# Optimization experiments

Hardware: AMD Instinct MI355X
Metric: run time of the kernel (lower is better)

## Reference

```python
"""One inference step of a 1-layer hybrid streaming encoder (Hymba-style parallel head groups).

Layer: h += W_out[ rms(conv group) | rms(attn group) ] over one combined in-projection of rms(h);
       h += squared-ReLU MLP(rms(h)); final RMSNorm.
Conv group: y = B * dwconv3(C * U) (causal, width 3).
Attn group: chunk-causal sliding-window GQA (8 q heads, 2 kv heads, hd 64). A query in chunk c sees
  chunks c-2..c (window 128 = two whole past chunks plus its own chunk) plus the 16 pinned meta-token
  rows. It uses learned per-head sinks and a shared T5 relative-position bias (32 buckets).
16 learned meta tokens are prepended to each new stream (positions 0..15) and dropped from y_prompt.

Inputs:
  x_prompt (BATCH, SEQ, D_MODEL), x_sample (DEC_BATCH, DEC_SEQ, D_MODEL)
  cache_k / cache_v        (DEPTH, DEC_BATCH, min(WINDOW, PAST_LEN), N_KV_HEADS, HEAD_DIM)
  cache_meta_k / _meta_v   (DEPTH, DEC_BATCH, N_META, N_KV_HEADS, HEAD_DIM)
  state_conv               (DEPTH, DEC_BATCH, CONV_W-1, CONV_DIM)   last conv-input rows
  weights (see setup_inputs)
Outputs (tuple):
  y_prompt       (BATCH, SEQ, D_MODEL)
  y_sample       (DEC_BATCH, DEC_SEQ, D_MODEL)
  p_k, p_v       (DEPTH, BATCH, min(WINDOW, SEQ), N_KV_HEADS, HEAD_DIM)   prompt window rows
  p_meta_k, p_meta_v (DEPTH, BATCH, N_META, N_KV_HEADS, HEAD_DIM)       pinned meta rows
  p_conv         (DEPTH, BATCH, CONV_W-1, CONV_DIM)
  s_k, s_v       (DEPTH, DEC_BATCH, DEC_SEQ, N_KV_HEADS, HEAD_DIM)       new rows of the sample
  s_conv         (DEPTH, DEC_BATCH, CONV_W-1, CONV_DIM)
"""
import math
import jax, jax.numpy as jnp
from jax import lax

D_MODEL = 1024
BATCH = 8
SEQ = 8192
DEPTH = 1
DEC_BATCH = 16
DEC_SEQ = 32
PAST_LEN = 4096

CHUNK = 64
N_META = 16
CONV_DIM = D_MODEL // 2
CONV_W = 3
N_HEADS = 8
N_KV_HEADS = 2
HEAD_DIM = 64
GROUP = N_HEADS // N_KV_HEADS
Q_DIM = N_HEADS * HEAD_DIM
KV_DIM = N_KV_HEADS * HEAD_DIM
MIX_DIM = CONV_DIM + Q_DIM
IN_DIM = 3 * CONV_DIM + Q_DIM + 2 * KV_DIM
WINDOW = 128
WIN_CHUNKS = WINDOW // CHUNK
N_BUCKETS = 32
MAX_DISTANCE = 128
D_FF = 4 * D_MODEL
EPS = 1e-6
SPLITS = [CONV_DIM, 2 * CONV_DIM, 3 * CONV_DIM, 3 * CONV_DIM + Q_DIM, 3 * CONV_DIM + Q_DIM + KV_DIM]


def rms_norm(x, g):
    xf = x.astype(jnp.float32)
    y = xf * lax.rsqrt(jnp.mean(xf * xf, axis=-1, keepdims=True) + EPS)
    return (y * g.astype(jnp.float32)).astype(x.dtype)


def t5_bucket(rp):
    nb = N_BUCKETS // 2
    max_exact = nb // 2
    ret = jnp.where(rp > 0, nb, 0)
    n = jnp.abs(rp)
    nf = jnp.maximum(n, 1).astype(jnp.float32)
    large = max_exact + (jnp.log(nf / max_exact) / math.log(MAX_DISTANCE / max_exact) * (nb - max_exact)).astype(jnp.int32)
    large = jnp.minimum(large, nb - 1)
    return ret + jnp.where(n < max_exact, n, large)


def rel_bias(table, q_pos, k_pos):
    b = table[t5_bucket(k_pos - q_pos)]
    b = jnp.moveaxis(b, -1, -3)
    return b.reshape(b.shape[:-3] + (N_KV_HEADS, GROUP) + b.shape[-2:]).astype(jnp.float32)


def sink_attention(q, k, v, bias, sinks, mask=None):
    s = jnp.einsum("...qhgd,...khd->...hgqk", q.astype(jnp.float32), k.astype(jnp.float32)) * (HEAD_DIM ** -0.5) + bias
    if mask is not None:
        s = jnp.where(mask, s, -jnp.inf)
    sink = sinks.astype(jnp.float32).reshape(N_KV_HEADS, GROUP, 1, 1)
    m = jnp.maximum(jnp.max(s, axis=-1, keepdims=True), sink)
    p = jnp.exp(s - m)
    denom = jnp.sum(p, axis=-1, keepdims=True) + jnp.exp(sink - m)
    o = jnp.einsum("...hgqk,...khd->...qhgd", p / denom, v.astype(jnp.float32))
    return o.astype(q.dtype)


def causal_conv(up, w, length):
    y = up[:, 0:length] * w[0]
    for j in range(1, CONV_W):
        y = y + up[:, j:j + length] * w[j]
    return y


def in_projection(xn, w_in):
    return jnp.split(xn @ w_in, SPLITS, axis=-1)


def prompt_mixer(xn, w_in, conv_w, sinks, table):
    bsz, L, _ = xn.shape
    b, c, u, q, k, v = in_projection(xn, w_in)
    uc = c * u
    up = jnp.pad(uc, ((0, 0), (CONV_W - 1, 0), (0, 0)))
    y_conv = b * causal_conv(up, conv_w, L)
    conv_state = uc[:, L - (CONV_W - 1):]
    q = q.reshape(bsz, L, N_KV_HEADS, GROUP, HEAD_DIM)
    k = k.reshape(bsz, L, N_KV_HEADS, HEAD_DIM)
    v = v.reshape(bsz, L, N_KV_HEADS, HEAD_DIM)
    km, vm = k[:, :N_META], v[:, :N_META]
    pm = jnp.arange(N_META, dtype=jnp.int32)
    o_meta = sink_attention(q[:, :N_META], km, vm, rel_bias(table, pm[:, None], pm[None, :]), sinks)
    S = L - N_META
    nc = S // CHUNK
    qf = q[:, N_META:].reshape(bsz, nc, CHUNK, N_KV_HEADS, GROUP, HEAD_DIM)

    def band(t):
        tp = jnp.pad(t, ((0, 0), (WIN_CHUNKS * CHUNK, 0), (0, 0), (0, 0)))
        tp = tp.reshape(bsz, nc + WIN_CHUNKS, CHUNK, N_KV_HEADS, HEAD_DIM)
        return jnp.concatenate([tp[:, j:j + nc] for j in range(WIN_CHUNKS + 1)], axis=2)

    def with_meta(tm, t):
        tmb = jnp.broadcast_to(tm[:, None], (bsz, nc) + tm.shape[1:])
        return jnp.concatenate([tmb, band(t)], axis=2)

    kf = with_meta(km, k[:, N_META:])
    vf = with_meta(vm, v[:, N_META:])
    ci = jnp.arange(nc, dtype=jnp.int32)[:, None, None]
    qi = jnp.arange(CHUNK, dtype=jnp.int32)[None, :, None]
    r = jnp.arange((WIN_CHUNKS + 1) * CHUNK, dtype=jnp.int32)[None, None, :]
    frame_k = ci * CHUNK - WIN_CHUNKS * CHUNK + r
    q_pos = N_META + ci * CHUNK + qi
    k_pos = jnp.concatenate([jnp.broadcast_to(pm[None, None, :], (nc, 1, N_META)), N_META + frame_k], axis=-1)
    valid = jnp.concatenate([jnp.ones((nc, 1, N_META), dtype=bool), frame_k >= 0], axis=-1)
    bias = rel_bias(table, q_pos, k_pos)
    o_f = sink_attention(qf, kf, vf, bias, sinks, valid[:, None, None])
    y_attn = jnp.concatenate([o_meta.reshape(bsz, N_META, Q_DIM), o_f.reshape(bsz, S, Q_DIM)], axis=1)
    n_keep = min(WINDOW, S)
    return y_conv, y_attn, k[:, L - n_keep:], v[:, L - n_keep:], km, vm, conv_state


def sample_mixer(xn, w_in, conv_w, sinks, table, ck, cv, cmk, cmv, conv_state):
    bsz, S, _ = xn.shape
    b, c, u, q, k, v = in_projection(xn, w_in)
    uc = c * u
    up = jnp.concatenate([conv_state.astype(uc.dtype), uc], axis=1)
    y_conv = b * causal_conv(up, conv_w, S)
    new_conv = up[:, S:]
    q = q.reshape(bsz, S, N_KV_HEADS, GROUP, HEAD_DIM)
    k = k.reshape(bsz, S, N_KV_HEADS, HEAD_DIM)
    v = v.reshape(bsz, S, N_KV_HEADS, HEAD_DIM)
    n_win = ck.shape[1]
    k_all = jnp.concatenate([cmk.astype(k.dtype), ck.astype(k.dtype), k], axis=1)
    v_all = jnp.concatenate([cmv.astype(v.dtype), cv.astype(v.dtype), v], axis=1)
    q_pos = N_META + PAST_LEN + jnp.arange(S, dtype=jnp.int32)[:, None]
    k_pos = jnp.concatenate([
        jnp.arange(N_META, dtype=jnp.int32),
        N_META + PAST_LEN - n_win + jnp.arange(n_win, dtype=jnp.int32),
        N_META + PAST_LEN + jnp.arange(S, dtype=jnp.int32)])[None, :]
    o = sink_attention(q, k_all, v_all, rel_bias(table, q_pos, k_pos), sinks)
    return y_conv, o.reshape(bsz, S, Q_DIM), k, v, new_conv


def merge(y_conv, y_attn, g_conv, g_attn, w_out):
    return jnp.concatenate([rms_norm(y_conv, g_conv), rms_norm(y_attn, g_attn)], axis=-1) @ w_out


def sq_relu_mlp(x, w_up, w_down):
    h = jax.nn.relu(x @ w_up)
    return (h * h) @ w_down


def setup_inputs(seed: int = 0) -> dict:
    key = jax.random.key(seed)
    ks = jax.random.split(key, 20)
    n_win = min(WINDOW, PAST_LEN)
    f32 = jnp.float32
    nrm = lambda k, s, sc: jax.random.normal(k, s, f32) * sc
    gain = lambda k, s: 1.0 + 0.02 * jax.random.normal(k, s, f32)
    return {
        "x_prompt": nrm(ks[0], (BATCH, SEQ, D_MODEL), 1.0),
        "x_sample": nrm(ks[1], (DEC_BATCH, DEC_SEQ, D_MODEL), 1.0),
        "cache_k": nrm(ks[2], (DEPTH, DEC_BATCH, n_win, N_KV_HEADS, HEAD_DIM), 1.0),
        "cache_v": nrm(ks[3], (DEPTH, DEC_BATCH, n_win, N_KV_HEADS, HEAD_DIM), 1.0),
        "cache_meta_k": nrm(ks[4], (DEPTH, DEC_BATCH, N_META, N_KV_HEADS, HEAD_DIM), 1.0),
        "cache_meta_v": nrm(ks[5], (DEPTH, DEC_BATCH, N_META, N_KV_HEADS, HEAD_DIM), 1.0),
        "state_conv": nrm(ks[6], (DEPTH, DEC_BATCH, CONV_W - 1, CONV_DIM), 1.0),
        "meta_tokens": nrm(ks[7], (N_META, D_MODEL), 1.0),
        "norm_mix": gain(ks[8], (DEPTH, D_MODEL)),
        "w_in": nrm(ks[9], (DEPTH, D_MODEL, IN_DIM), D_MODEL ** -0.5),
        "conv_w": nrm(ks[10], (DEPTH, CONV_W, CONV_DIM), CONV_W ** -0.5),
        "attn_sinks": nrm(ks[11], (DEPTH, N_HEADS), 0.5),
        "rel_bias_table": nrm(ks[12], (N_BUCKETS, N_HEADS), 0.2),
        "norm_conv_out": gain(ks[13], (DEPTH, CONV_DIM)),
        "norm_attn_out": gain(ks[14], (DEPTH, Q_DIM)),
        "w_out": nrm(ks[15], (DEPTH, MIX_DIM, D_MODEL), MIX_DIM ** -0.5),
        "norm_mlp": gain(ks[16], (DEPTH, D_MODEL)),
        "w_up": nrm(ks[17], (DEPTH, D_MODEL, D_FF), D_MODEL ** -0.5),
        "w_down": nrm(ks[18], (DEPTH, D_FF, D_MODEL), D_FF ** -0.5),
        "norm_final": gain(ks[19], (D_MODEL,)),
    }


def reference(x_prompt, x_sample, cache_k, cache_v, cache_meta_k, cache_meta_v, state_conv, meta_tokens,
              norm_mix, w_in, conv_w, attn_sinks, rel_bias_table, norm_conv_out, norm_attn_out, w_out,
              norm_mlp, w_up, w_down, norm_final):
    bsz = x_prompt.shape[0]
    hp = jnp.concatenate([jnp.broadcast_to(meta_tokens.astype(x_prompt.dtype)[None], (bsz, N_META, D_MODEL)), x_prompt], axis=1)
    hs = x_sample
    pk, pv, pmk, pmv, pc, sk, sv, sc = [], [], [], [], [], [], [], []
    for l in range(DEPTH):
        yc, ya, kw, vw, mk, mv, cs = prompt_mixer(rms_norm(hp, norm_mix[l]), w_in[l], conv_w[l], attn_sinks[l], rel_bias_table)
        hp = hp + merge(yc, ya, norm_conv_out[l], norm_attn_out[l], w_out[l])
        hp = hp + sq_relu_mlp(rms_norm(hp, norm_mlp[l]), w_up[l], w_down[l])
        pk.append(kw); pv.append(vw); pmk.append(mk); pmv.append(mv); pc.append(cs)
        yc, ya, kn, vn, cn = sample_mixer(rms_norm(hs, norm_mix[l]), w_in[l], conv_w[l], attn_sinks[l], rel_bias_table,
                                          cache_k[l], cache_v[l], cache_meta_k[l], cache_meta_v[l], state_conv[l])
        hs = hs + merge(yc, ya, norm_conv_out[l], norm_attn_out[l], w_out[l])
        hs = hs + sq_relu_mlp(rms_norm(hs, norm_mlp[l]), w_up[l], w_down[l])
        sk.append(kn); sv.append(vn); sc.append(cn)
    y_prompt = rms_norm(hp, norm_final)[:, N_META:]
    y_sample = rms_norm(hs, norm_final)
    return (y_prompt, y_sample, jnp.stack(pk), jnp.stack(pv), jnp.stack(pmk), jnp.stack(pmv), jnp.stack(pc),
            jnp.stack(sk), jnp.stack(sv), jnp.stack(sc))
```

## Files before the change

### kernel.hip

```cpp
#include <hip/hip_runtime.h>
#include <cstdio>
#include <cstdint>
namespace pg8 {
#define PG8_LAS __attribute__((address_space(3)))
typedef unsigned short bf16_t;
typedef short bf16x8 __attribute__((ext_vector_type(8)));
typedef float f32x4 __attribute__((ext_vector_type(4)));
typedef unsigned u32x4 __attribute__((ext_vector_type(4)));
constexpr int BM = 256, BK = 64, HALF = 128, HTB = HALF * BK * 2  , STAGE_BYTES = 8 * HTB, NXCD = 8, WGM = 8;

__host__ __device__ __forceinline__ int lds_byte(int r, int c) { const int st = (r >> 4) * 2 + (c >> 5), rr = r & 15, cc = c & 31, ob = rr * 64 + cc * 2; return st * 1024 + (ob ^ (((ob >> 9) & 1) << 5)); }
__host__ __device__ __forceinline__ void stage_rc(int b, int& R, int& C) { const int st = b / 1024, sb = b % 1024, swz = sb ^ (((sb >> 9) & 1) << 5); R = (st >> 1) * 16 + swz / 64; C = (st & 1) * 32 + (swz % 64) / 2; }
__host__ __device__ __forceinline__ int perm32(int rho) { const int n = rho >> 4, i = rho & 15; return 8 * (i >> 2) + 4 * n + (i & 3); }

struct Unit { int pm, pn; };
struct Gemm { const bf16_t* A; const bf16_t* Bt; int M, N, K; };

struct StaticOrder {
    int nM, nN, nwg, G, c;
    __host__ __device__ void init(int M, int N, int G_, int c_) { nM = M / BM; nN = N / BM; nwg = nM * nN; G = G_; c = c_; }
    __host__ __device__ bool next(int i, Unit& u) const {
        const long L = (long)i * G + c; if (L >= nwg) return false;
        int wgid = (int)L; { const int q = nwg / NXCD, r = nwg % NXCD, xcd = wgid % NXCD, off = wgid / NXCD; wgid = (xcd < r ? xcd * (q + 1) : r * (q + 1) + (xcd - r) * q) + off; }
        const int nig = WGM * nN, gid = wgid / nig, fm = gid * WGM, gsz = (nM - fm) < WGM ? (nM - fm) : WGM;
        u.pm = fm + ((wgid % nig) % gsz); u.pn = (wgid % nig) / gsz; return true;
    }
    __device__ __forceinline__ void a_ready(const Unit&) const {}
    __device__ __forceinline__ void done(const Unit&) const {}
};

__device__ __forceinline__ unsigned cvt_pk_bf16(float lo, float hi) { unsigned r; asm volatile("v_cvt_pk_bf16_f32 %0, %1, %2" : "=v"(r) : "v"(lo), "v"(hi)); return r; }
typedef unsigned u32x2 __attribute__((ext_vector_type(2)));
constexpr float RMS_EPS = 1e-6f;

struct EpiProj {
    static constexpr bool PERM = true, AFTER_DRAIN = false;
    bf16_t* O; int ldc;
    __device__ __forceinline__ void operator()(const f32x4 (&acc)[2][2][4][2], const Unit& u, int wr, int wc, int fr, int fq) const {
        const int row0 = u.pm * BM + wr * 64 + fr, col0 = u.pn * BM + wc * 32 + 8 * fq;
#pragma unroll
        for (int ai = 0; ai < 2; ++ai)
#pragma unroll
            for (int m = 0; m < 4; ++m) { bf16_t* rowp = O + (size_t)(row0 + ai * HALF + m * 16) * ldc + col0;
#pragma unroll
                for (int bj = 0; bj < 2; ++bj) { const f32x4 v0 = acc[ai][bj][m][0], v1 = acc[ai][bj][m][1];
                    u32x4 w; w.x = cvt_pk_bf16(v0[0], v0[1]); w.y = cvt_pk_bf16(v0[2], v0[3]); w.z = cvt_pk_bf16(v1[0], v1[1]); w.w = cvt_pk_bf16(v1[2], v1[3]);
                    *(u32x4*)(rowp + bj * HALF) = w; } }
    }
};
struct EpiUp {
    static constexpr bool PERM = true, AFTER_DRAIN = false;
    bf16_t* O; int ldc; const float* ssq;
    __device__ __forceinline__ void operator()(const f32x4 (&acc)[2][2][4][2], const Unit& u, int wr, int wc, int fr, int fq) const {
// ... 16 lines not shown
struct EpiOut {
    static constexpr bool PERM = false, AFTER_DRAIN = false;
    const float* xp; const float* xs; float* out; bf16_t* xn; float* ssq; int nprompt;
    __device__ __forceinline__ void operator()(const f32x4 (&acc)[2][2][4][2], const Unit& u, int wr, int wc, int fr, int fq) const {
        const int col0 = u.pn * BM + wc * 32 + 4 * fq;
#pragma unroll
        for (int ai = 0; ai < 2; ++ai)
#pragma unroll
            for (int m = 0; m < 4; ++m) { const int row = u.pm * BM + ai * HALF + wr * 64 + m * 16 + fr;
                const float* base = (row < nprompt) ? xp + (size_t)row * 1024 : xs + (size_t)(row - nprompt) * 1024;
                float q = 0.f;
#pragma unroll
                for (int bj = 0; bj < 2; ++bj)
#pragma unroll
                    for (int n = 0; n < 2; ++n) { const int c = col0 + bj * HALF + n * 16; const f32x4 h = *(const f32x4*)(base + c) + acc[ai][bj][m][n];
                        *(f32x4*)(out + (size_t)row * 1024 + c) = h; u32x2 w; w.x = cvt_pk_bf16(h[0], h[1]); w.y = cvt_pk_bf16(h[2], h[3]); *(u32x2*)(xn + (size_t)row * 1024 + c) = w;
                        q += (h[0] * h[0] + h[1] * h[1]) + (h[2] * h[2] + h[3] * h[3]); }
                q += __shfl_xor(q, 16); q += __shfl_xor(q, 32);
                if (fq == 0) ssq[(size_t)row * 16 + u.pn * 4 + wc] = q; }
    }
};
struct EpiDown {
    static constexpr bool PERM = false, AFTER_DRAIN = false;
    float* out;
    __device__ __forceinline__ void operator()(const f32x4 (&acc)[2][2][4][2], const Unit& u, int wr, int wc, int fr, int fq) const {
        const int col0 = u.pn * BM + wc * 32 + 4 * fq;
#pragma unroll
        for (int ai = 0; ai < 2; ++ai)
#pragma unroll
            for (int m = 0; m < 4; ++m) { const int row = u.pm * BM + ai * HALF + wr * 64 + m * 16 + fr; float* rowp = out + (size_t)row * 1024 + col0;
#pragma unroll
                for (int bj = 0; bj < 2; ++bj)
#pragma unroll
                    for (int n = 0; n < 2; ++n) { float* p = rowp + bj * HALF + n * 16; *(f32x4*)p = *(const f32x4*)p + acc[ai][bj][m][n]; } }
    }
};

template <class Epi, class Sched, bool ALIGN_EPI = false, bool SP2 = false>
__device__ __forceinline__ void gemm_phase(PG8_LAS unsigned char* lds, const Gemm g, const Sched& S, const Epi& E) {
    int tid_l = threadIdx.x; asm volatile("" : "+v"(tid_l));
    const int tid = tid_l, wid = __builtin_amdgcn_readfirstlane(tid >> 6), lane = tid & 63, wr = wid >> 2, wc = wid & 3, fr = lane & 15, fq = lane >> 4;
    const int K = g.K, nt = K / BK;
    unsigned voffA[2], voffB[2];
#pragma unroll
    for (int i = 0; i < 2; ++i) { int R, C; stage_rc(tid * 16 + i * 8192, R, C); const int Rb = Epi::PERM ? ((R & ~31) + perm32(R & 31)) : R;
        voffA[i] = (unsigned)(R * K + C) * 2u; voffB[i] = (unsigned)(Rb * K + C) * 2u; }
    const size_t kstep = (size_t)(BK * 2);
    const size_t hstep = (size_t)HALF * K * 2;
    const size_t tstep = 2 * hstep;
    const unsigned ldsw = (unsigned)wid * 1024u;
    const int aoff = lds_byte(wr * 64 + fr, fq * 8), boff = lds_byte(wc * 32 + fr, fq * 8);
#define PG8_SA(b, h) (((b) * 2 + (h)) * HTB)
#define PG8_SB(b, h) ((4 + (b) * 2 + (h)) * HTB)
#define PG8_STAGE(bufoff, gbase, voff) do { _Pragma("unroll") for (int _i = 0; _i < 2; ++_i) \
        __builtin_amdgcn_global_load_lds((const unsigned*)((const char*)(gbase) + (voff)[_i]), (PG8_LAS unsigned*)(lds + (bufoff) + ldsw + _i * 8192), 16, 0, 0); } while (0)
#define PG8_LDA(dst, b, h) do { _Pragma("unroll") for (int m = 0; m < 4; ++m) _Pragma("unroll") for (int k = 0; k < 2; ++k) dst[m][k] = *(const PG8_LAS bf16x8*)(lds + PG8_SA(b, h) + aoff + m * 2048 + k * 1024); } while (0)
#define PG8_LDB(dst, b, h) do { _Pragma("unroll") for (int n = 0; n < 2; ++n) _Pragma("unroll") for (int k = 0; k < 2; ++k) dst[n][k] = *(const PG8_LAS bf16x8*)(lds + PG8_SB(b, h) + boff + n * 2048 + k * 1024); } while (0)
#define PG8_MMA(ai, bj, At, Bt) do { __builtin_amdgcn_s_setprio(1); _Pragma("unroll") for (int m = 0; m < 4; ++m) _Pragma("unroll") for (int n = 0; n < 2; ++n) _Pragma("unroll") for (int k = 0; k < 2; ++k) \
        acc[ai][bj][m][n] = __builtin_amdgcn_mfma_f32_16x16x32_bf16(Bt[n][k], At[m][k], acc[ai][bj][m][n], 0, 0, 0); __builtin_amdgcn_s_setprio(0); } while (0)
#define PG8_WAIT_V(n) asm volatile("s_waitcnt vmcnt(" #n ")" ::: "memory")
#define PG8_WAIT_L(n) asm volatile("s_waitcnt lgkmcnt(" #n ")" ::: "memory")
#define PG8_BAR __builtin_amdgcn_s_barrier()
#define PG8_SCHED __builtin_amdgcn_sched_barrier(0)
    Unit cur, nxt; int ui = 0;
    if (!S.next(0, cur)) return;
    f32x4 acc[2][2][4][2];
#pragma unroll
    for (int a = 0; a < 2; ++a)
#pragma unroll
        for (int b = 0; b < 2; ++b)
#pragma unroll
            for (int m = 0; m < 4; ++m)
#pragma unroll
                for (int n = 0; n < 2; ++n) acc[a][b][m][n] = (f32x4){0.f, 0.f, 0.f, 0.f};
    bf16x8 At[4][2], B0[2][2], B1[2][2];
    const char* cA = (const char*)g.A + (size_t)cur.pm * tstep; const char* cB = (const char*)g.Bt + (size_t)cur.pn * tstep;
    S.a_ready(cur);
    if constexpr (SP2) {
        PG8_STAGE(PG8_SB(0, 0), cB, voffB); PG8_STAGE(PG8_SB(0, 1), cB + hstep, voffB); PG8_STAGE(PG8_SA(0, 0), cA, voffA); PG8_STAGE(PG8_SA(0, 1), cA + hstep, voffA);
        if (wr == 1) PG8_BAR;
        PG8_WAIT_V(2); PG8_BAR;
        PG8_STAGE(PG8_SB(1, 0), cB + kstep, voffB); PG8_STAGE(PG8_SA(1, 0), cA + kstep, voffA); PG8_STAGE(PG8_SB(1, 1), cB + hstep + kstep, voffB);
        PG8_WAIT_V(6); PG8_BAR;
    } else {
        PG8_STAGE(PG8_SB(0, 0), cB, voffB); PG8_STAGE(PG8_SA(0, 0), cA, voffA); PG8_STAGE(PG8_SB(0, 1), cB + hstep, voffB); PG8_STAGE(PG8_SA(0, 1), cA + hstep, voffA);
        if (wr == 1) PG8_BAR;
        PG8_WAIT_V(4); PG8_BAR;
        PG8_STAGE(PG8_SB(1, 0), cB + kstep, voffB); PG8_STAGE(PG8_SA(1, 0), cA + kstep, voffA); PG8_STAGE(PG8_SB(1, 1), cB + hstep + kstep, voffB);
        PG8_WAIT_V(6); PG8_BAR;
    }
    for (;;) {
        const bool has_next = S.next(ui + 1, nxt);
        const char* nA = has_next ? (const char*)g.A + (size_t)nxt.pm * tstep : cA; const char* nB = has_next ? (const char*)g.Bt + (size_t)nxt.pn * tstep : cB;
        for (int t = 0; t < nt; t += 2) {
            const bool last = (t == nt - 2);
            const char* a1 = cA + (size_t)(t + 1) * kstep;
            const char* a2 = last ? nA : cA + (size_t)(t + 2) * kstep; const char* b2 = last ? nB : cB + (size_t)(t + 2) * kstep;
            const char* a3 = a2 + kstep; const char* b3 = b2 + kstep;
            if (last && has_next) S.a_ready(nxt);
            if constexpr (SP2) {
            PG8_LDB(B0, 0, 0); PG8_LDB(B1, 0, 1); PG8_SCHED; PG8_LDA(At, 0, 0); PG8_STAGE(PG8_SA(1, 1), a1 + hstep, voffA);
            PG8_WAIT_V(8); PG8_WAIT_L(0); PG8_BAR; PG8_MMA(0, 0, At, B0); PG8_MMA(0, 1, At, B1); PG8_BAR; PG8_SCHED;
            PG8_LDA(At, 0, 1); PG8_STAGE(PG8_SB(0, 0), b2, voffB); PG8_STAGE(PG8_SB(0, 1), b2 + hstep, voffB); PG8_STAGE(PG8_SA(0, 0), a2, voffA);
            PG8_WAIT_V(8); PG8_WAIT_L(0); PG8_BAR; PG8_MMA(1, 0, At, B0); PG8_MMA(1, 1, At, B1); PG8_BAR; PG8_SCHED;
            PG8_LDB(B0, 1, 0); PG8_LDB(B1, 1, 1); PG8_SCHED; PG8_LDA(At, 1, 0); PG8_STAGE(PG8_SA(0, 1), a2 + hstep, voffA);
            PG8_WAIT_V(8); PG8_WAIT_L(0); PG8_BAR; PG8_MMA(0, 0, At, B0); PG8_MMA(0, 1, At, B1); PG8_BAR; PG8_SCHED;
            PG8_LDA(At, 1, 1); PG8_STAGE(PG8_SB(1, 0), b3, voffB); PG8_STAGE(PG8_SB(1, 1), b3 + hstep, voffB); PG8_STAGE(PG8_SA(1, 0), a3, voffA);
            PG8_WAIT_V(8); PG8_WAIT_L(0); PG8_BAR; PG8_MMA(1, 0, At, B0); PG8_MMA(1, 1, At, B1); PG8_BAR; PG8_SCHED;
            } else {
            PG8_LDB(B0, 0, 0); PG8_SCHED; PG8_LDA(At, 0, 0); PG8_STAGE(PG8_SA(1, 1), a1 + hstep, voffA);
            PG8_WAIT_L(8); PG8_BAR; PG8_WAIT_L(0); PG8_MMA(0, 0, At, B0); PG8_BAR; PG8_SCHED;
            PG8_LDB(B1, 0, 1); PG8_STAGE(PG8_SB(0, 0), b2, voffB);
            PG8_BAR; PG8_WAIT_L(0); PG8_MMA(0, 1, At, B1); PG8_BAR;
            PG8_LDA(At, 0, 1); PG8_STAGE(PG8_SA(0, 0), a2, voffA);
            PG8_BAR; PG8_WAIT_L(0); PG8_MMA(1, 0, At, B0); PG8_BAR; PG8_SCHED;
            PG8_STAGE(PG8_SB(0, 1), b2 + hstep, voffB);
// ... 40 lines not shown
}

constexpr int D = 1024, NIN = 2304, FF = 4096;
constexpr int NB = 8, SEQ = 8192, NPROMPT = NB * SEQ;
constexpr int SB = 16, SS = 32, NSAMP = SB * SS;
constexpr int MTOT = NPROMPT + NSAMP;
constexpr int NMETA = 16, CONVD = 512, QD = 512, KVD = 128, HD = 64;
constexpr int COL_B = 0, COL_C = 512, COL_U = 1024, COL_Q = 1536, COL_K = 2048, COL_V = 2176;
constexpr float EPS = 1e-6f;
constexpr float LOG2E = 1.4426950408889634f;
constexpr float C2 = 0.125f * LOG2E;
constexpr size_t O_YP = 0, O_YS = 67108864, O_PK = 67633152, O_PV = 67764224, O_PMK = 67895296, O_PMV = 67911680, O_PC = 67928064, O_SK = 67936256, O_SV = 68001792, O_SC = 68067328, O_END = 68083712;
constexpr size_t MiB = 1u << 20;
constexpr size_t WS_CTL = 0, CTL_ZERO_BYTES = 64 * 1024;
constexpr size_t WS_WIN = 2 * MiB, WS_WOUT = 8 * MiB, WS_WUP = 10 * MiB, WS_WDN = 18 * MiB;
constexpr size_t WS_METAPROJ = 26 * MiB;
constexpr size_t WS_METAKV = 26 * MiB + 256 * 1024;
constexpr size_t WS_SSQ = 27 * MiB;
constexpr size_t WS_XN2 = 32 * MiB;
constexpr size_t WS_XN0 = 161 * MiB;
constexpr size_t WS_PROJ = 290 * MiB;
constexpr size_t WS_MIX = 581 * MiB;
constexpr size_t WS_HID = 161 * MiB;
constexpr size_t WS_END = 710 * MiB;
static_assert(WS_SSQ + (size_t)MTOT * 16 * 4 <= WS_XN2 && WS_XN2 + (size_t)MTOT * D * 2 <= WS_XN0 && WS_XN0 + (size_t)MTOT * D * 2 <= WS_PROJ && WS_PROJ + (size_t)MTOT * NIN * 2 <= WS_MIX && WS_MIX + (size_t)MTOT * D * 2 <= WS_END && WS_HID + (size_t)MTOT * FF * 2 <= WS_END, "ws map");

constexpr int NWAVES = 8, NTHREADS = 512;
constexpr int LDS_BYTES = 147456;
constexpr int LDSCTL_OFF = 131072;

#define LAS __attribute__((address_space(3)))
typedef unsigned short bf16;
typedef unsigned v4u __attribute__((ext_vector_type(4)));
typedef float f32x4 __attribute__((ext_vector_type(4)));

__device__ __forceinline__ unsigned f2bf(float f) { unsigned u = __builtin_bit_cast(unsigned, f); return (u + 0x7fffu + ((u >> 16) & 1u)) >> 16; }
__device__ __forceinline__ unsigned pk2(float lo, float hi) { return f2bf(lo) | (f2bf(hi) << 16); }
__device__ __forceinline__ float bflo(unsigned w) { return __builtin_bit_cast(float, w << 16); }
__device__ __forceinline__ float bfhi(unsigned w) { return __builtin_bit_cast(float, w & 0xffff0000u); }
__device__ __forceinline__ float wave_sum(float v) {
#pragma unroll
    for (int o = 1; o < 64; o <<= 1) v += __shfl_xor(v, o);
    return v;
}

#define XB_TMO      128
#define XB_XCNT(j)  (256  + 64 * (j))
// ... 201 lines not shown
#pragma unroll
    for (int qt = 0; qt < NQT; ++qt) {
        float tot = 0.f;
#pragma unroll
        for (int h2 = 0; h2 < 8; ++h2) tot += SSQX[h2 * 64 + 32 * qt + q];
        const float rstd = 1.0f / sqrtf(tot * (1.f / QD) + EPS);
        bf16* mrow = MIX + (row0 + 32 * qt + q) * D + CONVD + 64 * h;
#pragma unroll
        for (int dt = 0; dt < 2; ++dt)
#pragma unroll
            for (int g4 = 0; g4 < 4; ++g4) { const int d0 = 32 * dt + 8 * g4 + 4 * hh; const f32x4 gv = *(const f32x4*)(g_attn + 64 * h + d0);
                pg8::u32x2 w; w.x = pg8::cvt_pk_bf16(O[qt][dt][4 * g4 + 0] * rstd * gv.x, O[qt][dt][4 * g4 + 1] * rstd * gv.y); w.y = pg8::cvt_pk_bf16(O[qt][dt][4 * g4 + 2] * rstd * gv.z, O[qt][dt][4 * g4 + 3] * rstd * gv.w);
                *(pg8::u32x2*)(mrow + d0) = w; }
    }
}

__global__ void __launch_bounds__(NTHREADS, 2) fwd_kernel(Params p) {
    extern __shared__ __attribute__((aligned(16))) unsigned char lds_raw[];
    LAS unsigned char* lds = (LAS unsigned char*)lds_raw;
    const int tid = threadIdx.x, lane = tid & 63, wave = __builtin_amdgcn_readfirstlane(tid >> 6);
    const int G = gridDim.x, bid = blockIdx.x;
    if (tid < 16) ((LAS unsigned*)(lds + LDSCTL_OFF))[tid] = 0u;
    __syncthreads();
    const XcdBarrier bar = xcd_barrier_post((unsigned*)(p.ws + WS_CTL) + 1024, (volatile LAS unsigned*)(lds + LDSCTL_OFF));
    unsigned char* ws = p.ws;
    const float* x_prompt = p.in[0]; const float* x_sample = p.in[1];
    const float* cache_k = p.in[2]; const float* cache_v = p.in[3]; const float* cache_mk = p.in[4]; const float* cache_mv = p.in[5];
    const float* state_conv = p.in[6]; const float* meta_tokens = p.in[7]; const float* g_mix = p.in[8]; const float* w_in = p.in[9];
    const float* conv_w = p.in[10]; const float* sinks = p.in[11]; const float* rel_table = p.in[12]; const float* g_conv = p.in[13];
    const float* g_attn = p.in[14]; const float* w_out = p.in[15]; const float* g_mlp = p.in[16]; const float* w_up = p.in[17];
    const float* w_down = p.in[18]; const float* g_final = p.in[19];
    float* out = p.out;
    bf16* WinT = (bf16*)(ws + WS_WIN); bf16* WoutT = (bf16*)(ws + WS_WOUT); bf16* WupT = (bf16*)(ws + WS_WUP); bf16* WdnT = (bf16*)(ws + WS_WDN);
    float* METAPROJ = (float*)(ws + WS_METAPROJ); bf16* METAKV = (bf16*)(ws + WS_METAKV); float* SSQ = (float*)(ws + WS_SSQ);
    bf16* XN0 = (bf16*)(ws + WS_XN0); bf16* PROJ = (bf16*)(ws + WS_PROJ); bf16* MIX = (bf16*)(ws + WS_MIX); bf16* XN2 = (bf16*)(ws + WS_XN2); bf16* HID = (bf16*)(ws + WS_HID);

    {
        if (bid < NIN / 64) {
            LAS float* xnT = (LAS float*)lds;
            LAS float* red = (LAS float*)(lds + 65536);
            for (int rr = 0; rr < 2; ++rr) { const int r = 2 * wave + rr; const f32x4* xr = (const f32x4*)(meta_tokens + (size_t)r * D) + lane; const f32x4* gr = (const f32x4*)g_mix + lane;
                f32x4 v[4]; float s = 0.f;
#pragma unroll
                for (int j = 0; j < 4; ++j) { v[j] = xr[64 * j]; s += (v[j].x * v[j].x + v[j].y * v[j].y) + (v[j].z * v[j].z + v[j].w * v[j].w); }
                const float rstd = 1.0f / sqrtf(wave_sum(s) * (1.f / D) + EPS);
#pragma unroll
                for (int j = 0; j < 4; ++j) { const f32x4 gg = gr[64 * j]; const int k = 4 * lane + 256 * j;
                    xnT[(k + 0) * 16 + r] = v[j].x * rstd * gg.x; xnT[(k + 1) * 16 + r] = v[j].y * rstd * gg.y; xnT[(k + 2) * 16 + r] = v[j].z * rstd * gg.z; xnT[(k + 3) * 16 + r] = v[j].w * rstd * gg.w; } }
            __syncthreads();
            const int n = 64 * bid + lane; float acc[16];
#pragma unroll
            for (int r = 0; r < 16; ++r) acc[r] = 0.f;
            for (int k = 128 * wave; k < 128 * wave + 128; ++k) { const float wv = w_in[(size_t)k * NIN + n]; const LAS f32x4* xs = (const LAS f32x4*)(xnT + k * 16);
#pragma unroll
                for (int q = 0; q < 4; ++q) { const f32x4 xv = xs[q]; acc[4 * q + 0] += xv.x * wv; acc[4 * q + 1] += xv.y * wv; acc[4 * q + 2] += xv.z * wv; acc[4 * q + 3] += xv.w * wv; } }
#pragma unroll
            for (int r = 0; r < 16; ++r) red[(wave * 16 + r) * 64 + lane] = acc[r];
            __syncthreads();
            for (int o = tid; o < 1024; o += NTHREADS) { const int r = o >> 6, l = o & 63; float s = 0.f;
#pragma unroll
// ... 4 lines not shown
#pragma unroll
                    for (int b = 0; b < NB; ++b) dst[(size_t)b * NMETA * 128] = s; } }
            __syncthreads();
        }
        LAS float* scr = (LAS float*)(lds + wave * 16384);
        const int gw = bid * NWAVES + wave, NGW = G * NWAVES;
        constexpr int I_IN = (D / 64) * (NIN / 32), I_OUT = (D / 64) * (D / 32), I_UP = (D / 64) * (FF / 32), I_DN = (FF / 64) * (D / 32);
        constexpr int NITEMS = I_IN + I_OUT + I_UP + I_DN;
        for (int it = gw; it < NITEMS; it += NGW) {
            int r = it;
            if (r < I_IN) { p0_transpose_item(w_in, D, NIN, WinT, nullptr, scr, r, lane); continue; } r -= I_IN;
            if (r < I_OUT) { p0_transpose_item(w_out, D, D, WoutT, nullptr, scr, r, lane); continue; } r -= I_OUT;
            if (r < I_UP) { p0_transpose_item(w_up, D, FF, WupT, g_mlp, scr, r, lane); continue; } r -= I_UP;
            p0_transpose_item(w_down, FF, D, WdnT, nullptr, scr, r, lane);
        }
        for (int m = gw; m < MTOT; m += NGW) {
            const float* xrow = (m < NPROMPT) ? x_prompt + (size_t)m * D : x_sample + (size_t)(m - NPROMPT) * D;
            rms_row_to_bf16(xrow, g_mix, XN0 + (size_t)m * D, lane);
        }
    }
    xcd_barrier(bar);

    {
        pg8::Gemm g{XN0, WinT, MTOT, NIN, D}; pg8::StaticOrder S; S.init(MTOT, NIN, G, bid);
        pg8::EpiProj E{PROJ, NIN};
        pg8::gemm_phase<pg8::EpiProj, pg8::StaticOrder, true, true>(lds, g, S, E);
    }
    xcd_barrier(bar);

    {
        LAS unsigned char* KIMG = lds;
        LAS unsigned char* VIMG = lds + 57344;
        LAS float* BREL = (LAS float*)(lds + 114688);
        LAS float* SSQX = (LAS float*)(lds + 114688 + 8192);
        for (int o = tid; o < 8 * 256; o += NTHREADS) { const int h = o >> 8, idx = o & 255; const int rel = idx - 191; BREL[o] = (idx < 255) ? rel_table[t5_bucket(rel) * 8 + h] * LOG2E : 0.f; }
        __syncthreads();
        const int NUNITS = NB * (SEQ / 64) + SB;
        for (int u = bid; u < NUNITS; u += G) {
            const bool isA = u < NB * (SEQ / 64);
            const int b = isA ? u / (SEQ / 64) : u - NB * (SEQ / 64);
            const int c = isA ? u % (SEQ / 64) : 0;
            const int ntok = isA ? 64 : 32, nwin = isA ? 192 : 160, nk = nwin + 16, ntiles = isA ? 7 : 6;
            const size_t row0 = isA ? (size_t)b * SEQ + 64 * c : (size_t)NPROMPT + 32 * b;
            for (int ch = tid; ch < ntiles * 32 * 32; ch += NTHREADS) { const int j = ch >> 5, cc = ch & 31;
                v4u val = (v4u){0u, 0u, 0u, 0u};
                if (j < nk) {
                    if (isA) {
                        if (j < 192) { const int tk = 64 * (c - 2) + j; if (tk >= 0) val = *(const v4u*)(PROJ + ((size_t)b * SEQ + tk) * NIN + COL_K + 8 * cc); }
                        else val = *(const v4u*)(METAKV + (j - 192) * 256 + 8 * cc);
                    } else {
                        const float* src = nullptr;
                        if (j < 128) src = (cc < 16 ? cache_k : cache_v) + ((size_t)b * 128 + j) * 128 + 8 * (cc & 15);
                        else if (j >= 160) src = (cc < 16 ? cache_mk : cache_mv) + ((size_t)b * 16 + (j - 160)) * 128 + 8 * (cc & 15);
// ... 33 lines not shown
                        const size_t row = row0 + t; const v4u bw = *(const v4u*)(PROJ + row * NIN + COL_B + ch);
                        float bv[8] = {bflo(bw.x), bfhi(bw.x), bflo(bw.y), bfhi(bw.y), bflo(bw.z), bfhi(bw.z), bflo(bw.w), bfhi(bw.w)};
                        float y[8]; float ss = 0.f;
#pragma unroll
                        for (int e = 0; e < 8; ++e) { y[e] = bv[e] * (w0[e] * ua[e] + w1[e] * ub[e] + w2[e] * uc[e]); ss += y[e] * y[e]; }
                        const float rstd = 1.0f / sqrtf(wave_sum(ss) * (1.f / CONVD) + EPS);
                        v4u w; w.x = pk2(y[0] * rstd * gc[0], y[1] * rstd * gc[1]); w.y = pk2(y[2] * rstd * gc[2], y[3] * rstd * gc[3]); w.z = pk2(y[4] * rstd * gc[4], y[5] * rstd * gc[5]); w.w = pk2(y[6] * rstd * gc[6], y[7] * rstd * gc[7]);
                        *(v4u*)(MIX + row * D + ch) = w;
                        const int last = isA ? (c == SEQ / 64 - 1 ? 64 : 1 << 30) : 32;
                        if (t >= last - 2) { float* dst = (isA ? out + O_PC + ((size_t)b * 2 + (t - (last - 2))) * CONVD : out + O_SC + ((size_t)b * 2 + (t - (last - 2))) * CONVD) + ch;
#pragma unroll
                            for (int e = 0; e < 8; ++e) dst[e] = uc[e]; }
                    }
#pragma unroll
                    for (int e = 0; e < 8; ++e) { ua[e] = ub[e]; ub[e] = uc[e]; }
                }
            }
            __syncthreads();
        }
    }
    xcd_barrier(bar);

    {
        pg8::Gemm g{MIX, WoutT, MTOT, D, D}; pg8::StaticOrder S; S.init(MTOT, D, G, bid);
        pg8::EpiOut E{x_prompt, x_sample, out, XN2, SSQ, NPROMPT};
        pg8::gemm_phase<pg8::EpiOut, pg8::StaticOrder, true, true>(lds, g, S, E);
    }
    xcd_barrier(bar);

    {
        pg8::Gemm g{XN2, WupT, MTOT, FF, D}; pg8::StaticOrder S; S.init(MTOT, FF, G, bid);
        pg8::EpiUp E{HID, FF, SSQ};
        pg8::gemm_phase<pg8::EpiUp, pg8::StaticOrder, true, true>(lds, g, S, E);
    }
    xcd_barrier(bar);

    {
        pg8::Gemm g{HID, WdnT, MTOT, D, FF}; pg8::StaticOrder S; S.init(MTOT, D, G, bid);
        pg8::EpiDown E{out};
        pg8::gemm_phase<pg8::EpiDown, pg8::StaticOrder, true, true>(lds, g, S, E);
    }
    xcd_barrier(bar);

    {
        const int gw = bid * NWAVES + wave, NGW = G * NWAVES;
        for (int m = gw; m < MTOT; m += NGW) {
            f32x4* xr = (f32x4*)(out + (size_t)m * D) + lane; const f32x4* gr = (const f32x4*)g_final + lane;
            f32x4 v[4]; float s = 0.f;
#pragma unroll
            for (int j = 0; j < 4; ++j) { v[j] = xr[64 * j]; s += (v[j].x * v[j].x + v[j].y * v[j].y) + (v[j].z * v[j].z + v[j].w * v[j].w); }
            const float rstd = 1.0f / sqrtf(wave_sum(s) * (1.f / D) + EPS);
#pragma unroll
            for (int j = 0; j < 4; ++j) { const f32x4 gg = gr[64 * j]; xr[64 * j] = v[j] * rstd * gg; }
        }
    }
}

extern "C" void kernel_launch(void* const* d_in, const int* in_sizes, int n_in, void* d_out, int out_size, void* d_ws, size_t ws_size, hipStream_t stream) {
    static int grid = 0;
    if (grid == 0) {
        if (n_in != 20 || in_sizes[0] != NPROMPT * D || out_size != (int)O_END || ws_size < WS_END) { fprintf(stderr, "kernel_launch: unexpected shapes (n_in %d, in0 %d, out %d, ws %zu)\n", n_in, n_in > 0 ? in_sizes[0] : -1, out_size, ws_size); grid = -1; return; }
        int dev = 0, cus = 0, per_cu = 0;
        if (hipGetDevice(&dev) != hipSuccess || hipDeviceGetAttribute(&cus, hipDeviceAttributeMultiprocessorCount, dev) != hipSuccess) { grid = -1; return; }
        if (hipFuncSetAttribute((const void*)fwd_kernel, hipFuncAttributeMaxDynamicSharedMemorySize, LDS_BYTES) != hipSuccess) { fprintf(stderr, "kernel_launch: hipFuncSetAttribute failed\n"); grid = -1; return; }
        if (hipOccupancyMaxActiveBlocksPerMultiprocessor(&per_cu, (const void*)fwd_kernel, NTHREADS, LDS_BYTES) != hipSuccess || per_cu < 1) { fprintf(stderr, "kernel_launch: occupancy query says %d blocks per CU\n", per_cu); (void)hipGetLastError(); grid = -1; return; }
        grid = cus;
    }
    if (grid < 0) return;
    Params p{};
    for (int i = 0; i < 20; ++i) p.in[i] = (const float*)d_in[i];
    p.out = (float*)d_out; p.ws = (unsigned char*)d_ws;
    if (hipMemsetAsync((char*)d_ws + WS_CTL, 0, CTL_ZERO_BYTES, stream) != hipSuccess) { fprintf(stderr, "kernel_launch: memset failed\n"); return; }
    hipLaunchKernelGGL(fwd_kernel, dim3(grid), dim3(NTHREADS), LDS_BYTES, stream, p);
// ... 4 lines not shown
```

Measured before the change: 2.141 ms.

## Split-K the sample rows of the down-projection and reduce partials in final norm

Adds a PhaseOrder scheduler that hands out full-K tiles for prompt rows and splits the sample-row tiles of the down-projection GEMM into 16 K-slices. The partial sums go to a workspace slab and are added into the residual inside the final RMSNorm pass. The aim is to fill idle workgroups left by the tile-count tail. Kernel arguments are also read straight from the kernarg segment in each phase, likely to lower register pressure. The cost is extra slab traffic, and the hardcoded kernarg offsets are fragile.

Result: faster. 2.063 ms (-3.6%).

```diff
diff --git a/kernel.hip b/kernel.hip
--- a/kernel.hip
+++ b/kernel.hip
@@ -13,13 +13,13 @@
 __host__ __device__ __forceinline__ void stage_rc(int b, int& R, int& C) { const int st = b / 1024, sb = b % 1024, swz = sb ^ (((sb >> 9) & 1) << 5); R = (st >> 1) * 16 + swz / 64; C = (st & 1) * 32 + (swz % 64) / 2; }
 __host__ __device__ __forceinline__ int perm32(int rho) { const int n = rho >> 4, i = rho & 15; return 8 * (i >> 2) + 4 * n + (i & 3); }
 
-struct Unit { int pm, pn; };
+struct Unit { int pm, pn, kofs, nt, ks; };
 struct Gemm { const bf16_t* A; const bf16_t* Bt; int M, N, K; };
 
 struct StaticOrder {
     int nM, nN, nwg, G, c;
-    __host__ __device__ void init(int M, int N, int G_, int c_) { nM = M / BM; nN = N / BM; nwg = nM * nN; G = G_; c = c_; }
-    __host__ __device__ bool next(int i, Unit& u) const {
+    __host__ __device__ __forceinline__ void init(int M, int N, int G_, int c_) { nM = M / BM; nN = N / BM; nwg = nM * nN; G = G_; c = c_; }
+    __host__ __device__ __forceinline__ bool next(int i, Unit& u) const {
         const long L = (long)i * G + c; if (L >= nwg) return false;
         int wgid = (int)L; { const int q = nwg / NXCD, r = nwg % NXCD, xcd = wgid % NXCD, off = wgid / NXCD; wgid = (xcd < r ? xcd * (q + 1) : r * (q + 1) + (xcd - r) * q) + off; }
         const int nig = WGM * nN, gid = wgid / nig, fm = gid * WGM, gsz = (nM - fm) < WGM ? (nM - fm) : WGM;
@@ -29,6 +29,26 @@
     __device__ __forceinline__ void done(const Unit&) const {}
 };
 
+template <int NMP, int NMS, int N, int K, int KSPLIT>
+struct PhaseOrder {
+    static constexpr int nN = N / BM, nwg = NMP * nN, ntfull = K / BK, nextra = NMS * nN * KSPLIT;
+    int G, c;
+    __device__ __forceinline__ void init(int G_, int c_) { G = G_; c = c_; }
+    __device__ __forceinline__ Unit get(int i) const {
+        const int L = i * G + c; Unit u;
+        if (L < nwg) {
+            int wgid = L; { constexpr int q = nwg / NXCD, r = nwg % NXCD; const int xcd = wgid % NXCD, off = wgid / NXCD; wgid = (xcd < r ? xcd * (q + 1) : r * (q + 1) + (xcd - r) * q) + off; }
+            constexpr int nig = WGM * nN; const int gid = wgid / nig, fm = gid * WGM, gsz = (NMP - fm) < WGM ? (NMP - fm) : WGM;
+            u.pm = fm + ((wgid % nig) % gsz); u.pn = (wgid % nig) / gsz; u.kofs = 0; u.nt = ntfull; u.ks = 0;
+        } else {
+            const int e = L - nwg;
+            u.ks = e % KSPLIT; u.pn = (e / KSPLIT) % nN; u.pm = NMP + e / (KSPLIT * nN); u.nt = (e < nextra) ? ntfull / KSPLIT : 0; u.kofs = u.ks * (ntfull / KSPLIT) * BK;
+        }
+        return u;
+    }
+    __device__ __forceinline__ void a_ready(const Unit&) const {}
+    __device__ __forceinline__ void done(const Unit&) const {}
+};
 __device__ __forceinline__ unsigned cvt_pk_bf16(float lo, float hi) { unsigned r; asm volatile("v_cvt_pk_bf16_f32 %0, %1, %2" : "=v"(r) : "v"(lo), "v"(hi)); return r; }
 typedef unsigned u32x2 __attribute__((ext_vector_type(2)));
 constexpr float RMS_EPS = 1e-6f;
@@ -91,17 +111,29 @@
 };
 struct EpiDown {
     static constexpr bool PERM = false, AFTER_DRAIN = false;
-    float* out;
+    float* out; float* slab; int nMp; int nsrows;
     __device__ __forceinline__ void operator()(const f32x4 (&acc)[2][2][4][2], const Unit& u, int wr, int wc, int fr, int fq) const {
         const int col0 = u.pn * BM + wc * 32 + 4 * fq;
-#pragma unroll
-        for (int ai = 0; ai < 2; ++ai)
-#pragma unroll
-            for (int m = 0; m < 4; ++m) { const int row = u.pm * BM + ai * HALF + wr * 64 + m * 16 + fr; float* rowp = out + (size_t)row * 1024 + col0;
-#pragma unroll
-                for (int bj = 0; bj < 2; ++bj)
-#pragma unroll
-                    for (int n = 0; n < 2; ++n) { float* p = rowp + bj * HALF + n * 16; *(f32x4*)p = *(const f32x4*)p + acc[ai][bj][m][n]; } }
+        if (u.pm < nMp) {
+#pragma unroll
+            for (int ai = 0; ai < 2; ++ai)
+#pragma unroll
+                for (int m = 0; m < 4; ++m) { const int row = u.pm * BM + ai * HALF + wr * 64 + m * 16 + fr; float* rowp = out + (size_t)row * 1024 + col0;
+#pragma unroll
+                    for (int bj = 0; bj < 2; ++bj)
+#pragma unroll
+                        for (int n = 0; n < 2; ++n) { float* p = rowp + bj * HALF + n * 16; *(f32x4*)p = *(const f32x4*)p + acc[ai][bj][m][n]; } }
+        } else {
+            float* sl = slab + (size_t)u.ks * nsrows * 1024;
+#pragma unroll
+            for (int ai = 0; ai < 2; ++ai)
+#pragma unroll
+                for (int m = 0; m < 4; ++m) { const int row = (u.pm - nMp) * BM + ai * HALF + wr * 64 + m * 16 + fr; float* rowp = sl + (size_t)row * 1024 + col0;
+#pragma unroll
+                    for (int bj = 0; bj < 2; ++bj)
+#pragma unroll
+                        for (int n = 0; n < 2; ++n) *(f32x4*)(rowp + bj * HALF + n * 16) = acc[ai][bj][m][n]; }
+        }
     }
 };
 
@@ -109,7 +141,7 @@
 __device__ __forceinline__ void gemm_phase(PG8_LAS unsigned char* lds, const Gemm g, const Sched& S, const Epi& E) {
     int tid_l = threadIdx.x; asm volatile("" : "+v"(tid_l));
     const int tid = tid_l, wid = __builtin_amdgcn_readfirstlane(tid >> 6), lane = tid & 63, wr = wid >> 2, wc = wid & 3, fr = lane & 15, fq = lane >> 4;
-    const int K = g.K, nt = K / BK;
+    const int K = g.K;
     unsigned voffA[2], voffB[2];
 #pragma unroll
     for (int i = 0; i < 2; ++i) { int R, C; stage_rc(tid * 16 + i * 8192, R, C); const int Rb = Epi::PERM ? ((R & ~31) + perm32(R & 31)) : R;
@@ -131,8 +163,8 @@
 #define PG8_WAIT_L(n) asm volatile("s_waitcnt lgkmcnt(" #n ")" ::: "memory")
 #define PG8_BAR __builtin_amdgcn_s_barrier()
 #define PG8_SCHED __builtin_amdgcn_sched_barrier(0)
-    Unit cur, nxt; int ui = 0;
-    if (!S.next(0, cur)) return;
+    Unit cur = S.get(0), nxt; int ui = 0;
+    if (cur.nt == 0) return;
     f32x4 acc[2][2][4][2];
 #pragma unroll
     for (int a = 0; a < 2; ++a)
@@ -143,7 +175,7 @@
 #pragma unroll
                 for (int n = 0; n < 2; ++n) acc[a][b][m][n] = (f32x4){0.f, 0.f, 0.f, 0.f};
     bf16x8 At[4][2], B0[2][2], B1[2][2];
-    const char* cA = (const char*)g.A + (size_t)cur.pm * tstep; const char* cB = (const char*)g.Bt + (size_t)cur.pn * tstep;
+    const char* cA = (const char*)g.A + (size_t)cur.pm * tstep + (size_t)cur.kofs * 2; const char* cB = (const char*)g.Bt + (size_t)cur.pn * tstep + (size_t)cur.kofs * 2;
     S.a_ready(cur);
     if constexpr (SP2) {
         PG8_STAGE(PG8_SB(0, 0), cB, voffB); PG8_STAGE(PG8_SB(0, 1), cB + hstep, voffB); PG8_STAGE(PG8_SA(0, 0), cA, voffA); PG8_STAGE(PG8_SA(0, 1), cA + hstep, voffA);
@@ -159,8 +191,9 @@
         PG8_WAIT_V(6); PG8_BAR;
     }
     for (;;) {
-        const bool has_next = S.next(ui + 1, nxt);
-        const char* nA = has_next ? (const char*)g.A + (size_t)nxt.pm * tstep : cA; const char* nB = has_next ? (const char*)g.Bt + (size_t)nxt.pn * tstep : cB;
+        nxt = S.get(ui + 1); const bool has_next = nxt.nt != 0;
+        const char* nA = has_next ? (const char*)g.A + (size_t)nxt.pm * tstep + (size_t)nxt.kofs * 2 : cA; const char* nB = has_next ? (const char*)g.Bt + (size_t)nxt.pn * tstep + (size_t)nxt.kofs * 2 : cB;
+        const int nt = cur.nt;
         for (int t = 0; t < nt; t += 2) {
             const bool last = (t == nt - 2);
             const char* a1 = cA + (size_t)(t + 1) * kstep;
@@ -247,7 +280,9 @@
 constexpr size_t WS_PROJ = 290 * MiB;
 constexpr size_t WS_MIX = 581 * MiB;
 constexpr size_t WS_HID = 161 * MiB;
+constexpr size_t WS_SLAB = 678 * MiB;
 constexpr size_t WS_END = 710 * MiB;
+constexpr int DN_KSPLIT = 16;
 static_assert(WS_SSQ + (size_t)MTOT * 16 * 4 <= WS_XN2 && WS_XN2 + (size_t)MTOT * D * 2 <= WS_XN0 && WS_XN0 + (size_t)MTOT * D * 2 <= WS_PROJ && WS_PROJ + (size_t)MTOT * NIN * 2 <= WS_MIX && WS_MIX + (size_t)MTOT * D * 2 <= WS_END && WS_HID + (size_t)MTOT * FF * 2 <= WS_END, "ws map");
 
 constexpr int NWAVES = 8, NTHREADS = 512;
@@ -495,20 +530,17 @@
     const int G = gridDim.x, bid = blockIdx.x;
     if (tid < 16) ((LAS unsigned*)(lds + LDSCTL_OFF))[tid] = 0u;
     __syncthreads();
-    const XcdBarrier bar = xcd_barrier_post((unsigned*)(p.ws + WS_CTL) + 1024, (volatile LAS unsigned*)(lds + LDSCTL_OFF));
-    unsigned char* ws = p.ws;
-    const float* x_prompt = p.in[0]; const float* x_sample = p.in[1];
-    const float* cache_k = p.in[2]; const float* cache_v = p.in[3]; const float* cache_mk = p.in[4]; const float* cache_mv = p.in[5];
-    const float* state_conv = p.in[6]; const float* meta_tokens = p.in[7]; const float* g_mix = p.in[8]; const float* w_in = p.in[9];
-    const float* conv_w = p.in[10]; const float* sinks = p.in[11]; const float* rel_table = p.in[12]; const float* g_conv = p.in[13];
-    const float* g_attn = p.in[14]; const float* w_out = p.in[15]; const float* g_mlp = p.in[16]; const float* w_up = p.in[17];
-    const float* w_down = p.in[18]; const float* g_final = p.in[19];
-    float* out = p.out;
-    bf16* WinT = (bf16*)(ws + WS_WIN); bf16* WoutT = (bf16*)(ws + WS_WOUT); bf16* WupT = (bf16*)(ws + WS_WUP); bf16* WdnT = (bf16*)(ws + WS_WDN);
-    float* METAPROJ = (float*)(ws + WS_METAPROJ); bf16* METAKV = (bf16*)(ws + WS_METAKV); float* SSQ = (float*)(ws + WS_SSQ);
-    bf16* XN0 = (bf16*)(ws + WS_XN0); bf16* PROJ = (bf16*)(ws + WS_PROJ); bf16* MIX = (bf16*)(ws + WS_MIX); bf16* XN2 = (bf16*)(ws + WS_XN2); bf16* HID = (bf16*)(ws + WS_HID);
-
+    const XcdBarrier bar = xcd_barrier_post((unsigned*)(*(unsigned char* const __attribute__((address_space(4)))*)((const __attribute__((address_space(4))) unsigned char*)__builtin_amdgcn_kernarg_segment_ptr() + 168) + WS_CTL) + 1024, (volatile LAS unsigned*)(lds + LDSCTL_OFF));
+#define KARGS() const __attribute__((address_space(4))) unsigned char* ka_ = (const __attribute__((address_space(4))) unsigned char*)__builtin_amdgcn_kernarg_segment_ptr(); asm volatile("" : "+s"(ka_))
+#define KIN(i) (*(const float* const __attribute__((address_space(4)))*)(ka_ + 8 * (i)))
+#define KOUT() (*(float* const __attribute__((address_space(4)))*)(ka_ + 160))
+#define KWS() (*(unsigned char* const __attribute__((address_space(4)))*)(ka_ + 168))
     {
+        KARGS(); unsigned char* ws = KWS(); float* out = KOUT();
+        const float* x_prompt = KIN(0); const float* x_sample = KIN(1); const float* meta_tokens = KIN(7); const float* g_mix = KIN(8); const float* w_in = KIN(9);
+        const float* w_out = KIN(15); const float* g_mlp = KIN(16); const float* w_up = KIN(17); const float* w_down = KIN(18);
+        bf16* WinT = (bf16*)(ws + WS_WIN); bf16* WoutT = (bf16*)(ws + WS_WOUT); bf16* WupT = (bf16*)(ws + WS_WUP); bf16* WdnT = (bf16*)(ws + WS_WDN);
+        float* METAPROJ = (float*)(ws + WS_METAPROJ); bf16* METAKV = (bf16*)(ws + WS_METAKV); bf16* XN0 = (bf16*)(ws + WS_XN0);
         if (bid < NIN / 64) {
             LAS float* xnT = (LAS float*)lds;
             LAS float* red = (LAS float*)(lds + 65536);
@@ -559,13 +591,18 @@
     xcd_barrier(bar);
 
     {
-        pg8::Gemm g{XN0, WinT, MTOT, NIN, D}; pg8::StaticOrder S; S.init(MTOT, NIN, G, bid);
+        KARGS(); unsigned char* ws = KWS(); bf16* WinT = (bf16*)(ws + WS_WIN); bf16* XN0 = (bf16*)(ws + WS_XN0); bf16* PROJ = (bf16*)(ws + WS_PROJ);
+        pg8::Gemm g{XN0, WinT, MTOT, NIN, D}; typedef pg8::PhaseOrder<NPROMPT / 256, NSAMP / 256, NIN, D, 1> Ord; Ord S; S.init(G, bid);
         pg8::EpiProj E{PROJ, NIN};
-        pg8::gemm_phase<pg8::EpiProj, pg8::StaticOrder, true, true>(lds, g, S, E);
+        pg8::gemm_phase<pg8::EpiProj, Ord, true, true>(lds, g, S, E);
     }
     xcd_barrier(bar);
 
     {
+        KARGS(); unsigned char* ws = KWS(); float* out = KOUT();
+        const float* cache_k = KIN(2); const float* cache_v = KIN(3); const float* cache_mk = KIN(4); const float* cache_mv = KIN(5); const float* state_conv = KIN(6);
+        const float* conv_w = KIN(10); const float* sinks = KIN(11); const float* rel_table = KIN(12); const float* g_conv = KIN(13); const float* g_attn = KIN(14);
+        const float* METAPROJ = (const float*)(ws + WS_METAPROJ); const bf16* METAKV = (const bf16*)(ws + WS_METAKV); const bf16* PROJ = (const bf16*)(ws + WS_PROJ); bf16* MIX = (bf16*)(ws + WS_MIX);
         LAS unsigned char* KIMG = lds;
         LAS unsigned char* VIMG = lds + 57344;
         LAS float* BREL = (LAS float*)(lds + 114688);
@@ -645,33 +682,45 @@
     xcd_barrier(bar);
 
     {
-        pg8::Gemm g{MIX, WoutT, MTOT, D, D}; pg8::StaticOrder S; S.init(MTOT, D, G, bid);
+        KARGS(); unsigned char* ws = KWS(); float* out = KOUT(); const float* x_prompt = KIN(0); const float* x_sample = KIN(1);
+        bf16* WoutT = (bf16*)(ws + WS_WOUT); bf16* MIX = (bf16*)(ws + WS_MIX); bf16* XN2 = (bf16*)(ws + WS_XN2); float* SSQ = (float*)(ws + WS_SSQ);
+        pg8::Gemm g{MIX, WoutT, MTOT, D, D}; typedef pg8::PhaseOrder<NPROMPT / 256, NSAMP / 256, D, D, 1> Ord; Ord S; S.init(G, bid);
         pg8::EpiOut E{x_prompt, x_sample, out, XN2, SSQ, NPROMPT};
-        pg8::gemm_phase<pg8::EpiOut, pg8::StaticOrder, true, true>(lds, g, S, E);
+        pg8::gemm_phase<pg8::EpiOut, Ord, true, true>(lds, g, S, E);
     }
     xcd_barrier(bar);
 
     {
-        pg8::Gemm g{XN2, WupT, MTOT, FF, D}; pg8::StaticOrder S; S.init(MTOT, FF, G, bid);
+        KARGS(); unsigned char* ws = KWS(); bf16* WupT = (bf16*)(ws + WS_WUP); bf16* XN2 = (bf16*)(ws + WS_XN2); float* SSQ = (float*)(ws + WS_SSQ); bf16* HID = (bf16*)(ws + WS_HID);
+        pg8::Gemm g{XN2, WupT, MTOT, FF, D}; typedef pg8::PhaseOrder<NPROMPT / 256, NSAMP / 256, FF, D, 1> Ord; Ord S; S.init(G, bid);
         pg8::EpiUp E{HID, FF, SSQ};
-        pg8::gemm_phase<pg8::EpiUp, pg8::StaticOrder, true, true>(lds, g, S, E);
+        pg8::gemm_phase<pg8::EpiUp, Ord, true, true>(lds, g, S, E);
     }
     xcd_barrier(bar);
 
     {
-        pg8::Gemm g{HID, WdnT, MTOT, D, FF}; pg8::StaticOrder S; S.init(MTOT, D, G, bid);
-        pg8::EpiDown E{out};
-        pg8::gemm_phase<pg8::EpiDown, pg8::StaticOrder, true, true>(lds, g, S, E);
+        KARGS(); unsigned char* ws = KWS(); float* out = KOUT(); bf16* WdnT = (bf16*)(ws + WS_WDN); bf16* HID = (bf16*)(ws + WS_HID);
+        pg8::Gemm g{HID, WdnT, MTOT, D, FF}; typedef pg8::PhaseOrder<NPROMPT / 256, NSAMP / 256, D, FF, DN_KSPLIT> Ord; Ord S; S.init(G, bid);
+        pg8::EpiDown E{out, (float*)(ws + WS_SLAB), NPROMPT / 256, NSAMP};
+        pg8::gemm_phase<pg8::EpiDown, Ord, true, true>(lds, g, S, E);
     }
     xcd_barrier(bar);
 
     {
+        KARGS(); unsigned char* ws = KWS(); float* out = KOUT(); const float* g_final = KIN(19);
         const int gw = bid * NWAVES + wave, NGW = G * NWAVES;
         for (int m = gw; m < MTOT; m += NGW) {
             f32x4* xr = (f32x4*)(out + (size_t)m * D) + lane; const f32x4* gr = (const f32x4*)g_final + lane;
             f32x4 v[4]; float s = 0.f;
 #pragma unroll
-            for (int j = 0; j < 4; ++j) { v[j] = xr[64 * j]; s += (v[j].x * v[j].x + v[j].y * v[j].y) + (v[j].z * v[j].z + v[j].w * v[j].w); }
+            for (int j = 0; j < 4; ++j) v[j] = xr[64 * j];
+            if (m >= NPROMPT) {
+                const f32x4* sl = (const f32x4*)((const float*)(ws + WS_SLAB) + (size_t)(m - NPROMPT) * D) + lane;
+                for (int ks = 0; ks < DN_KSPLIT; ++ks, sl += (size_t)NSAMP * D / 4) {
+#pragma unroll
+                    for (int j = 0; j < 4; ++j) v[j] += sl[64 * j]; } }
+#pragma unroll
+            for (int j = 0; j < 4; ++j) s += (v[j].x * v[j].x + v[j].y * v[j].y) + (v[j].z * v[j].z + v[j].w * v[j].w);
             const float rstd = 1.0f / sqrtf(wave_sum(s) * (1.f / D) + EPS);
 #pragma unroll
             for (int j = 0; j < 4; ++j) { const f32x4 gg = gr[64 * j]; xr[64 * j] = v[j] * rstd * gg; }
```
